# Optimization experiments

Measured on AMD Instinct MI355X. Metric: run time of the kernel, lower is better.

Reference implementation:

```python
import jax
import jax.numpy as jnp
from jax import lax
import numpy as np

D_MODEL = 4096
BATCH = 4
SEQ = 2048
DEPTH = 1
DEC_BATCH = 128
DEC_SEQ = 8

GLA_WIDTH = D_MODEL // 2
GLA_HEADS = 4
GLA_DK = GLA_WIDTH // 2 // GLA_HEADS
GLA_DV = GLA_WIDTH // GLA_HEADS
GLA_QK = GLA_HEADS * GLA_DK
GLA_GATE_RANK = 16
GLA_TAU = 16.0
GLA_CHUNK = 64
RWKV_WIDTH = D_MODEL // 2
RWKV_HEAD = 64
RWKV_HEADS = RWKV_WIDTH // RWKV_HEAD
RWKV_W_LORA = 96
RWKV_A_LORA = 96
RWKV_G_LORA = 256
RWKV_SIZES = (RWKV_WIDTH, RWKV_W_LORA, RWKV_WIDTH, RWKV_WIDTH, RWKV_A_LORA, RWKV_G_LORA)
RWKV_COLS = sum(RWKV_SIZES)
RWKV_SPLITS = tuple(int(s) for s in np.cumsum(RWKV_SIZES)[:-1])
GN_EPS = 64e-5
IN_SIZES = (GLA_QK, GLA_QK, GLA_WIDTH, GLA_GATE_RANK, GLA_WIDTH, RWKV_COLS, D_MODEL, D_MODEL)
IN_TOTAL = sum(IN_SIZES)
IN_SPLITS = tuple(int(s) for s in np.cumsum(IN_SIZES)[:-1])
D_FF = 11008
CONV_W = 3
P_DIM = 256
EPS = 1e-6


def rmsnorm(x, gain):
    xf = x.astype(jnp.float32)
    y = xf * lax.rsqrt(jnp.mean(xf * xf, axis=-1, keepdims=True) + EPS)
    return (y * gain.astype(jnp.float32)).astype(x.dtype)


def gla_chunked(q, k, v, log_a, s0):
    B, L, H, _ = q.shape
    c = min(GLA_CHUNK, L)
    n = -(-L // c)
    pad = n * c - L

    def blocks(t):
        t = jnp.pad(t, ((0, 0), (0, pad), (0, 0), (0, 0)))
        return t.reshape(B, n, c, H, t.shape[-1]).transpose(1, 0, 3, 2, 4)

    causal = jnp.tril(jnp.ones((c, c), dtype=bool))

    def step(S, blk):
        qb, kb, vb, ab = blk
        b = jnp.cumsum(ab, axis=2)
        b_end = b[:, :, -1:, :]
        qd = qb * jnp.exp(b)
        kd = kb * jnp.exp(-b)
        att = jnp.where(causal, jnp.einsum('bhtd,bhsd->bhts', qd, kd), 0.0)
        o = jnp.einsum('bhts,bhsv->bhtv', att, vb) + jnp.einsum('bhtd,bhdv->bhtv', qd, S)
        S = S * jnp.exp(b_end[:, :, 0, :, None]) + jnp.einsum('bhsd,bhsv->bhdv', kb * jnp.exp(b_end - b), vb)
        return S, o

    S, o = lax.scan(step, s0.astype(jnp.float32), (blocks(q), blocks(k), blocks(v), blocks(log_a)))
    o = o.transpose(1, 0, 3, 2, 4).reshape(B, n * c, H, -1)[:, :L]
    return o, S


def rwkv7_scan(r, w, k, v, kk, a, s0):
    def step(S, inp):
        r_t, w_t, k_t, v_t, kk_t, a_t = inp
        sa = jnp.einsum('bhvk,bhk->bhv', S, -kk_t)
        S = (S * w_t[:, :, None, :] + sa[..., None] * (kk_t * a_t)[:, :, None, :]
             + v_t[..., None] * k_t[:, :, None, :])
        return S, jnp.einsum('bhvk,bhk->bhv', S, r_t)

    xs = tuple(jnp.swapaxes(t, 0, 1) for t in (r, w, k, v, kk, a))
    S, o = lax.scan(step, s0.astype(jnp.float32), xs)
    return jnp.swapaxes(o, 0, 1), S


def layer(x, p, s_gla, s_rwkv, s_shift, s_conv,
          w_in, w_alpha2, b_alpha, gla_norm, w_branch_a,
          mu_shift, w0, w_decay2, a0, w_iclr2, w_gate2, k_k, k_a, r_k, ln_x_w, ln_x_b, w_branch_b,
          w_out, g_pre_mix, g_post_mix, g_pre_ffn, g_post_ffn,
          w_up, conv_w, conv_b, w_down, g_pe, w_pe_gate, w_pe):
    B, L, _ = x.shape
    f32 = jnp.float32
    h = rmsnorm(x, g_pre_mix)
    proj = h @ w_in
    q, k, v, za, zg, zr, gate_a, gate_b = jnp.split(proj, IN_SPLITS, axis=-1)

    q = q.reshape(B, L, GLA_HEADS, GLA_DK).astype(f32) * (GLA_DK ** -0.5)
    k = k.reshape(B, L, GLA_HEADS, GLA_DK).astype(f32)
    v = v.reshape(B, L, GLA_HEADS, GLA_DV).astype(f32)
    log_a = (jax.nn.log_sigmoid((za @ w_alpha2 + b_alpha).astype(f32)) / GLA_TAU).reshape(B, L, GLA_HEADS, GLA_DK)
    o_a, s_gla_new = gla_chunked(q, k, v, log_a, s_gla)
    o_a = o_a * lax.rsqrt(jnp.mean(o_a * o_a, axis=-1, keepdims=True) + EPS) * gla_norm.astype(f32)
    o_a = o_a.reshape(B, L, GLA_WIDTH).astype(x.dtype) * jax.nn.silu(zg)
    y_a = o_a @ w_branch_a

    prev = jnp.concatenate([s_shift[:, None, :].astype(zr.dtype), zr[:, :-1]], axis=1)
    zs = zr + (prev - zr) * mu_shift
    new_shift = zr[:, -1]
    r, xw, kr, vr, xa, xg = jnp.split(zs, RWKV_SPLITS, axis=-1)
    w_log = -jax.nn.softplus(-(w0 + jnp.tanh(xw) @ w_decay2).astype(f32)) - 0.5
    decay = jnp.exp(-jnp.exp(w_log))
    a = jax.nn.sigmoid((a0 + xa @ w_iclr2).astype(f32))
    g = jax.nn.sigmoid(xg) @ w_gate2
    kr = kr.astype(f32)

    def heads(t):
        return t.reshape(B, L, RWKV_HEADS, RWKV_HEAD)

    kk = heads(kr * k_k.astype(f32))
    kk = kk / jnp.maximum(jnp.sqrt(jnp.sum(kk * kk, axis=-1, keepdims=True)), 1e-12)
    kr = kr * (1.0 + (a - 1.0) * k_a.astype(f32))
    rh, kh, vh = heads(r.astype(f32)), heads(kr), heads(vr.astype(f32))
    o_b, s_rwkv_new = rwkv7_scan(rh, heads(decay), kh, vh, kk, heads(a), s_rwkv)
    mu = jnp.mean(o_b, axis=-1, keepdims=True)
    var = jnp.mean(jnp.square(o_b - mu), axis=-1, keepdims=True)
    o_b = ((o_b - mu) * lax.rsqrt(var + GN_EPS)).reshape(B, L, RWKV_WIDTH) * ln_x_w + ln_x_b
    bonus = jnp.sum(rh * kh * r_k.astype(f32), axis=-1, keepdims=True) * vh
    o_b = o_b + bonus.reshape(B, L, RWKV_WIDTH)
    y_b = (o_b.astype(x.dtype) * g) @ w_branch_b

    mixed = jax.nn.sigmoid(gate_a) * y_a + jax.nn.sigmoid(gate_b) * y_b
    x = x + rmsnorm(mixed @ w_out, g_post_mix)

    hf = rmsnorm(x, g_pre_ffn)
    up_g, up_v = jnp.split(hf @ w_up, 2, axis=-1)
    gpad = jnp.concatenate([s_conv.astype(up_g.dtype), up_g], axis=1)
    conv = conv_b + gpad[:, 0:L] * conv_w[0]
    for j in range(1, CONV_W):
        conv = conv + gpad[:, j:j + L] * conv_w[j]
    new_conv = gpad[:, L:]
    f = (jax.nn.gelu(conv) * up_v) @ w_down
    x = x + rmsnorm(f, g_post_ffn)

    x = x + jax.nn.sigmoid(rmsnorm(x, g_pe) @ w_pe_gate) * (p.astype(x.dtype) @ w_pe)
    return x, s_gla_new, s_rwkv_new, new_shift, new_conv


def setup_inputs(seed: int = 0) -> dict:
    key = jax.random.key(seed)
    ks = iter(jax.random.split(key, 48))
    f32 = jnp.float32

    def nrm(shape, scale):
        return jax.random.normal(next(ks), shape, f32) * scale

    def unif(shape, lo, hi):
        return jax.random.uniform(next(ks), shape, f32, lo, hi)

    def gain(n):
        return 1.0 + nrm((DEPTH, n), 0.02)

    return {
        'x_prompt': nrm((BATCH, SEQ, D_MODEL), 1.0),
        'x_sample': nrm((DEC_BATCH, DEC_SEQ, D_MODEL), 1.0),
        'state_gla': nrm((DEPTH, DEC_BATCH, GLA_HEADS, GLA_DK, GLA_DV), 0.5),
        'state_rwkv': nrm((DEPTH, DEC_BATCH, RWKV_HEADS, RWKV_HEAD, RWKV_HEAD), 0.3),
        'state_shift': nrm((DEPTH, DEC_BATCH, RWKV_COLS), 1.0),
        'state_ffn_conv': nrm((DEPTH, DEC_BATCH, CONV_W - 1, D_FF), 1.0),
        'p_prompt': nrm((DEPTH, BATCH, SEQ, P_DIM), 1.0),
        'p_sample': nrm((DEPTH, DEC_BATCH, DEC_SEQ, P_DIM), 1.0),
        'w_in': nrm((DEPTH, D_MODEL, IN_TOTAL), D_MODEL ** -0.5),
        'w_alpha2': nrm((DEPTH, GLA_GATE_RANK, GLA_QK), GLA_GATE_RANK ** -0.5),
        'b_alpha': unif((DEPTH, GLA_QK), -1.0, 4.0),
        'gla_norm': gain(GLA_DV),
        'w_branch_a': nrm((DEPTH, GLA_WIDTH, D_MODEL), GLA_WIDTH ** -0.5),
        'mu_shift': unif((DEPTH, RWKV_COLS), 0.0, 1.0),
        'w0': unif((DEPTH, RWKV_WIDTH), -4.0, 1.0),
        'w_decay2': nrm((DEPTH, RWKV_W_LORA, RWKV_WIDTH), 0.1),
        'a0': nrm((DEPTH, RWKV_WIDTH), 0.1),
        'w_iclr2': nrm((DEPTH, RWKV_A_LORA, RWKV_WIDTH), RWKV_A_LORA ** -0.5),
        'w_gate2': nrm((DEPTH, RWKV_G_LORA, RWKV_WIDTH), RWKV_G_LORA ** -0.5),
        'k_k': 0.85 + nrm((DEPTH, RWKV_WIDTH), 0.02),
        'k_a': gain(RWKV_WIDTH),
        'r_k': nrm((DEPTH, RWKV_HEADS, RWKV_HEAD), 0.1),
        'ln_x_w': gain(RWKV_WIDTH),
        'ln_x_b': nrm((DEPTH, RWKV_WIDTH), 0.02),
        'w_branch_b': nrm((DEPTH, RWKV_WIDTH, D_MODEL), RWKV_WIDTH ** -0.5),
        'w_out': nrm((DEPTH, D_MODEL, D_MODEL), D_MODEL ** -0.5),
        'g_pre_mix': gain(D_MODEL),
        'g_post_mix': gain(D_MODEL),
        'g_pre_ffn': gain(D_MODEL),
        'g_post_ffn': gain(D_MODEL),
        'w_up': nrm((DEPTH, D_MODEL, 2 * D_FF), D_MODEL ** -0.5),
        'conv_w': nrm((DEPTH, CONV_W, D_FF), CONV_W ** -0.5),
        'conv_b': nrm((DEPTH, D_FF), 0.02),
        'w_down': nrm((DEPTH, D_FF, D_MODEL), D_FF ** -0.5),
        'g_pe': gain(D_MODEL),
        'w_pe_gate': nrm((DEPTH, D_MODEL, D_MODEL), D_MODEL ** -0.5),
        'w_pe': nrm((DEPTH, P_DIM, D_MODEL), P_DIM ** -0.5),
    }


def reference(x_prompt, x_sample, state_gla, state_rwkv, state_shift, state_ffn_conv, p_prompt, p_sample,
              w_in, w_alpha2, b_alpha, gla_norm, w_branch_a,
              mu_shift, w0, w_decay2, a0, w_iclr2, w_gate2, k_k, k_a, r_k, ln_x_w, ln_x_b, w_branch_b,
              w_out, g_pre_mix, g_post_mix, g_pre_ffn, g_post_ffn,
              w_up, conv_w, conv_b, w_down, g_pe, w_pe_gate, w_pe):
    params = (w_in, w_alpha2, b_alpha, gla_norm, w_branch_a,
              mu_shift, w0, w_decay2, a0, w_iclr2, w_gate2, k_k, k_a, r_k, ln_x_w, ln_x_b, w_branch_b,
              w_out, g_pre_mix, g_post_mix, g_pre_ffn, g_post_ffn,
              w_up, conv_w, conv_b, w_down, g_pe, w_pe_gate, w_pe)
    yp, ys = x_prompt, x_sample
    gla_p, rwkv_p, shift_p, conv_p = [], [], [], []
    gla_s, rwkv_s, shift_s, conv_s = [], [], [], []
    for i in range(DEPTH):
        lp = tuple(t[i] for t in params)
        z_gla = jnp.zeros((BATCH, GLA_HEADS, GLA_DK, GLA_DV), jnp.float32)
        z_rwkv = jnp.zeros((BATCH, RWKV_HEADS, RWKV_HEAD, RWKV_HEAD), jnp.float32)
        z_shift = jnp.zeros((BATCH, RWKV_COLS), x_prompt.dtype)
        z_conv = jnp.zeros((BATCH, CONV_W - 1, D_FF), x_prompt.dtype)
        yp, sg, sr, ss, sc = layer(yp, p_prompt[i], z_gla, z_rwkv, z_shift, z_conv, *lp)
        gla_p.append(sg); rwkv_p.append(sr); shift_p.append(ss); conv_p.append(sc)
        ys, sg, sr, ss, sc = layer(ys, p_sample[i], state_gla[i], state_rwkv[i], state_shift[i],
                                   state_ffn_conv[i], *lp)
        gla_s.append(sg); rwkv_s.append(sr); shift_s.append(ss); conv_s.append(sc)
    return (yp, ys,
            jnp.stack(gla_p), jnp.stack(rwkv_p), jnp.stack(shift_p), jnp.stack(conv_p),
            jnp.stack(gla_s), jnp.stack(rwkv_s), jnp.stack(shift_s), jnp.stack(conv_s))
```

## Files before the change

kernel.hip:

```cpp
#include <hip/hip_runtime.h>
#include <cstdio>
#include <cstdint>
#ifndef MK_ONE_LAUNCH
#define MK_ONE_LAUNCH 1
#endif
namespace pg8 {
#define PG8_LAS __attribute__((address_space(3)))
typedef unsigned short bf16_t;
typedef short bf16x8 __attribute__((ext_vector_type(8)));
typedef float f32x4 __attribute__((ext_vector_type(4)));
typedef unsigned u32x4 __attribute__((ext_vector_type(4)));
constexpr int BM = 256, BK = 64, HALF = 128, HTB = HALF * BK * 2  , STAGE_BYTES = 8 * HTB, NXCD = 8, WGM = 8;

__host__ __device__ __forceinline__ int lds_byte(int r, int c) { const int st = (r >> 4) * 2 + (c >> 5), rr = r & 15, cc = c & 31, ob = rr * 64 + cc * 2; return st * 1024 + (ob ^ (((ob >> 9) & 1) << 5)); }
__host__ __device__ __forceinline__ void stage_rc(int b, int& R, int& C) { const int st = b / 1024, sb = b % 1024, swz = sb ^ (((sb >> 9) & 1) << 5); R = (st >> 1) * 16 + swz / 64; C = (st & 1) * 32 + (swz % 64) / 2; }
__host__ __device__ __forceinline__ int perm32(int rho) { const int n = rho >> 4, i = rho & 15; return 8 * (i >> 2) + 4 * n + (i & 3); }

struct Unit { int pm, pn, k0, nt, part; };
struct Gemm { const bf16_t* A; const bf16_t* Bt; int M, N, K; const bf16_t* A2; const bf16_t* Bt2; };

struct StaticOrder {
    int nM, nN, nwg, G, c, ntk, lim;
    __host__ __device__ __forceinline__ void init(int M, int N, int K, int G_, int c_) { nM = M / BM; nN = N / BM; nwg = nM * nN; G = G_; c = c_; ntk = K / BK; lim = nwg; }
    __host__ __device__ __forceinline__ bool next(int i, Unit& u) const { const long L = (long)i * G + c; if (L >= lim) return false; tile(L, u); return true; }
// ... 688 lines not shown
}
struct RwSet { v4u fa0, fa1, fr0, fr1, fn, fx, fm, fs0, fs1, fs2, fs3; f32x4 g0, g1, g2, g3; v2u vt; };
__device__ __forceinline__ void rw_load(RwSet& S, const unsigned char* arr1, const unsigned char* arr2, size_t uc, int lane, int ws) {
    const unsigned char* p1 = arr1 + uc * RW_A1 + lane * 16; const unsigned char* p2 = arr2 + uc * RW_A2; const int r16 = lane & 15, q = lane >> 4;
    S.fa0 = *(const v4u*)p1; S.fa1 = *(const v4u*)(p1 + 1024); S.fr0 = *(const v4u*)(p1 + 2048); S.fr1 = *(const v4u*)(p1 + 3072); S.fn = *(const v4u*)(p1 + 4096); S.fx = *(const v4u*)(p1 + 5120); S.fm = *(const v4u*)(p1 + 6144);
    S.fs0 = *(const v4u*)(p2 + lane * 16); S.fs1 = *(const v4u*)(p2 + 1024 + lane * 16); S.fs2 = *(const v4u*)(p2 + 2048 + lane * 16); S.fs3 = *(const v4u*)(p2 + 3072 + lane * 16);
    const unsigned char* gp = p2 + 4096 + 16 * q; S.g0 = *(const f32x4*)gp; S.g1 = *(const f32x4*)(gp + 64); S.g2 = *(const f32x4*)(gp + 128); S.g3 = *(const f32x4*)(gp + 192);
    S.vt = *(const v2u*)(p2 + 4352 + (16 * ws + r16) * 32 + 8 * q);
}
__device__ __forceinline__ bf16x8v rw_bc(unsigned a, unsigned b, unsigned c, unsigned d) { v4u t; t.x = a; t.y = b; t.z = c; t.w = d; return __builtin_bit_cast(bf16x8v, t); }
typedef __bf16 rw_bf2 __attribute__((ext_vector_type(2)));
__device__ __forceinline__ unsigned cvt_pk_bf16(float lo, float hi) { const pg8::f32x2 v = {lo, hi}; return __builtin_bit_cast(unsigned, __builtin_convertvector(v, rw_bf2)); }
__device__ __forceinline__ void rw_step(const RwSet& S, f32x4 (&H)[4], float* ob) {
    const bf16x8v hb0 = rw_bc(cvt_pk_bf16(H[0][0], H[0][1]), cvt_pk_bf16(H[0][2], H[0][3]), cvt_pk_bf16(H[1][0], H[1][1]), cvt_pk_bf16(H[1][2], H[1][3]));
    const bf16x8v hb1 = rw_bc(cvt_pk_bf16(H[2][0], H[2][1]), cvt_pk_bf16(H[2][2], H[2][3]), cvt_pk_bf16(H[3][0], H[3][1]), cvt_pk_bf16(H[3][2], H[3][3]));
    const f32x4 z = {0.f, 0.f, 0.f, 0.f};
    f32x4 Y = __builtin_amdgcn_mfma_f32_16x16x32_bf16(__builtin_bit_cast(bf16x8v, S.fa0), hb0, z, 0, 0, 0);
    Y = __builtin_amdgcn_mfma_f32_16x16x32_bf16(__builtin_bit_cast(bf16x8v, S.fa1), hb1, Y, 0, 0, 0);
    Y = __builtin_amdgcn_mfma_f32_16x16x32_bf16(__builtin_bit_cast(bf16x8v, S.fn), rw_bc(0u, 0u, S.vt.x, S.vt.y), Y, 0, 0, 0);
    const f32x4 U = __builtin_amdgcn_mfma_f32_16x16x32_bf16(__builtin_bit_cast(bf16x8v, S.fx), rw_bc(cvt_pk_bf16(Y[0], Y[1]), cvt_pk_bf16(Y[2], Y[3]), 0u, 0u), z, 0, 0, 0);
    const bf16x8v ub = rw_bc(cvt_pk_bf16(U[0], U[1]), cvt_pk_bf16(U[2], U[3]), S.vt.x, S.vt.y);
    f32x4 O = __builtin_amdgcn_mfma_f32_16x16x32_bf16(__builtin_bit_cast(bf16x8v, S.fr0), hb0, z, 0, 0, 0);
    O = __builtin_amdgcn_mfma_f32_16x16x32_bf16(__builtin_bit_cast(bf16x8v, S.fr1), hb1, O, 0, 0, 0);
    O = __builtin_amdgcn_mfma_f32_16x16x32_bf16(__builtin_bit_cast(bf16x8v, S.fm), ub, O, 0, 0, 0);
    H[0] = __builtin_amdgcn_mfma_f32_16x16x32_bf16(__builtin_bit_cast(bf16x8v, S.fs0), ub, H[0] * S.g0, 0, 0, 0);
    H[1] = __builtin_amdgcn_mfma_f32_16x16x32_bf16(__builtin_bit_cast(bf16x8v, S.fs1), ub, H[1] * S.g1, 0, 0, 0);
    H[2] = __builtin_amdgcn_mfma_f32_16x16x32_bf16(__builtin_bit_cast(bf16x8v, S.fs2), ub, H[2] * S.g2, 0, 0, 0);
    H[3] = __builtin_amdgcn_mfma_f32_16x16x32_bf16(__builtin_bit_cast(bf16x8v, S.fs3), ub, H[3] * S.g3, 0, 0, 0);
    ob[0] = O[0]; ob[2048] = O[1]; ob[4096] = O[2]; ob[6144] = O[3];
}
__device__ __forceinline__ void rwkv_chunk_scan(int lane, int ws, const unsigned char* arr1, const unsigned char* arr2, int bh, float* Sout, float* OB) {
    const int r16 = lane & 15, q = lane >> 4, b = bh >> 5, h = bh & 31;
    f32x4 H[4];
#pragma unroll
    for (int i = 0; i < 4; ++i) H[i] = (f32x4){0.f, 0.f, 0.f, 0.f};
    const size_t uc0 = (size_t)bh * RW_NCH;
    float* ob = OB + (size_t)(b * SEQ + 4 * q) * 2048 + h * 64 + 16 * ws + r16;
    RwSet A, B, C; rw_load(A, arr1, arr2, uc0, lane, ws); rw_load(B, arr1, arr2, uc0 + 1, lane, ws);
    static_assert(RW_NCH % 3 == 2, "loop below: groups of three chunks, then two");
    for (int c = 0; c < RW_NCH - 2; c += 3) {
        rw_load(C, arr1, arr2, uc0 + c + 2, lane, ws);
        rw_step(A, H, ob + (size_t)c * 16 * 2048);
        rw_load(A, arr1, arr2, uc0 + c + 3, lane, ws);
        rw_step(B, H, ob + (size_t)(c + 1) * 16 * 2048);
        rw_load(B, arr1, arr2, uc0 + c + 4, lane, ws);
        rw_step(C, H, ob + (size_t)(c + 2) * 16 * 2048);
    }
    rw_step(A, H, ob + (size_t)(RW_NCH - 2) * 16 * 2048);
    rw_step(B, H, ob + (size_t)(RW_NCH - 1) * 16 * 2048);
#pragma unroll
    for (int kt = 0; kt < 4; ++kt) *(f32x4*)(Sout + (16 * ws + r16) * 64 + 16 * kt + 4 * q) = H[kt];
}

__device__ __forceinline__ bf16x8v ldfrag(const bf16* p) { return *(const bf16x8v*)p; }
__device__ __forceinline__ void gla_prep_unit(Frame& F, const bf16* proj, const bf16* L1, const float* b_alpha, bf16* QD, bf16* KDDT, bf16* VT, bf16* ATT, float* EB, int ci, int h) {
    constexpr int LS = 264, VLS = 520;
    LAS bf16* qd_s = (LAS bf16*)F.lds; LAS bf16* kd_s = qd_s + 64 * LS; LAS bf16* kdd_s = kd_s + 64 * LS; LAS float* tot = (LAS float*)(kdd_s + 64 * LS);
    LAS bf16* v_s = (LAS bf16*)F.lds;
    int tid_ = F.tid; asm volatile("" : "+v"(tid_));
    const int tid = tid_, lane = tid & 63, w = F.wave, dg = tid & 31, ts = tid >> 5, m0 = (ci >> 5) * SEQ + (ci & 31) * 64, u = ci * 4 + h;
    v4u l1v[4], qv[4], kv[4], vv[8];
#pragma unroll
    for (int i = 0; i < 4; ++i) { const size_t m = (size_t)(m0 + 4 * ts + i); l1v[i] = *(const v4u*)(L1 + m * NL1 + h * 256 + 8 * dg);
        qv[i] = *(const v4u*)(proj + m * NPROJ + CQ + h * 256 + 8 * dg); kv[i] = *(const v4u*)(proj + m * NPROJ + CK + h * 256 + 8 * dg); }
    float ba[8]; { const f32x4 b0 = *(const f32x4*)(b_alpha + h * 256 + 8 * dg), b1 = *(const f32x4*)(b_alpha + h * 256 + 8 * dg + 4); ba[0] = b0.x; ba[1] = b0.y; ba[2] = b0.z; ba[3] = b0.w; ba[4] = b1.x; ba[5] = b1.y; ba[6] = b1.z; ba[7] = b1.w; }
    __syncthreads();
    float bt[4][8];
    { float run[8];
#pragma unroll
      for (int e = 0; e < 8; ++e) run[e] = 0.f;
#pragma unroll
      for (int i = 0; i < 4; ++i) { const unsigned xw[4] = {l1v[i].x, l1v[i].y, l1v[i].z, l1v[i].w};
#pragma unroll
          for (int e = 0; e < 8; ++e) { const float x = ((e & 1) ? bfhi(xw[e >> 1]) : bflo(xw[e >> 1])) + ba[e]; run[e] += -(fmaxf(-x, 0.f) + __logf(1.0f + __expf(-fabsf(x)))) * 0.0625f; bt[i][e] = run[e]; }
          __builtin_amdgcn_sched_barrier(0); }
      *(LAS f32x4*)(tot + ts * 256 + 8 * dg) = (f32x4){run[0], run[1], run[2], run[3]}; *(LAS f32x4*)(tot + ts * 256 + 8 * dg + 4) = (f32x4){run[4], run[5], run[6], run[7]}; }
    WG_BAR();
    float off[8], be[8];
#pragma unroll
    for (int e = 0; e < 8; ++e) { off[e] = 0.f; be[e] = 0.f; }
#pragma unroll
    for (int s = 0; s < 16; ++s) { const f32x4 a = *(const LAS f32x4*)(tot + s * 256 + 8 * dg), b = *(const LAS f32x4*)(tot + s * 256 + 8 * dg + 4); const float t8[8] = {a.x, a.y, a.z, a.w, b.x, b.y, b.z, b.w}; const bool pre = s < ts;
#pragma unroll
        for (int e = 0; e < 8; ++e) { be[e] += t8[e]; off[e] += pre ? t8[e] : 0.f; } }
    if (ts == 0) { *(f32x4*)(EB + (size_t)u * 256 + 8 * dg) = (f32x4){__expf(be[0]), __expf(be[1]), __expf(be[2]), __expf(be[3])}; *(f32x4*)(EB + (size_t)u * 256 + 8 * dg + 4) = (f32x4){__expf(be[4]), __expf(be[5]), __expf(be[6]), __expf(be[7])}; }
#pragma unroll
    for (int i = 0; i < 4; ++i) { const int t = 4 * ts + i; const unsigned qw[4] = {qv[i].x, qv[i].y, qv[i].z, qv[i].w}, kw[4] = {kv[i].x, kv[i].y, kv[i].z, kv[i].w};
        float qd[8], kd[8], kdd[8];
#pragma unroll
        for (int e = 0; e < 8; ++e) { const float b = bt[i][e] + off[e], q = (e & 1) ? bfhi(qw[e >> 1]) : bflo(qw[e >> 1]), k = (e & 1) ? bfhi(kw[e >> 1]) : bflo(kw[e >> 1]);
            qd[e] = q * 0.0625f * __expf(b); kd[e] = k * __expf(-b); kdd[e] = k * __expf(be[e] - b); }
        v4u oq, ok, okk; oq.x = pk2(qd[0], qd[1]); oq.y = pk2(qd[2], qd[3]); oq.z = pk2(qd[4], qd[5]); oq.w = pk2(qd[6], qd[7]);
        ok.x = pk2(kd[0], kd[1]); ok.y = pk2(kd[2], kd[3]); ok.z = pk2(kd[4], kd[5]); ok.w = pk2(kd[6], kd[7]);
        okk.x = pk2(kdd[0], kdd[1]); okk.y = pk2(kdd[2], kdd[3]); okk.z = pk2(kdd[4], kdd[5]); okk.w = pk2(kdd[6], kdd[7]);
        *(v4u*)(QD + (size_t)(m0 + t) * 1024 + h * 256 + 8 * dg) = oq;
        *(LAS v4u*)(qd_s + t * LS + 8 * dg) = oq; *(LAS v4u*)(kd_s + t * LS + 8 * dg) = ok; *(LAS v4u*)(kdd_s + t * LS + 8 * dg) = okk;
        __builtin_amdgcn_sched_barrier(0); }
    WG_BAR();
#pragma unroll
    for (int i = 0; i < 8; ++i) { const int p = tid + 512 * i; vv[i] = *(const v4u*)(proj + (size_t)(m0 + (p >> 6)) * NPROJ + CV + h * 512 + 8 * (p & 63)); }
    {
        const int d = tid & 255, half = tid >> 8; unsigned kp[16];
#pragma unroll
        for (int i = 0; i < 32; ++i) { const unsigned x = kdd_s[(32 * half + i) * LS + d]; if (i & 1) kp[i >> 1] |= x << 16; else kp[i >> 1] = x; }
        v4u* kd4 = (v4u*)(KDDT + ((size_t)u * 256 + d) * 64 + 32 * half);
#pragma unroll
// ... 63 lines not shown
        GP_LOAD(PA, c + 1);
        const int m0 = b * SEQ + c * 64;
        bf16x8v Bv[4][2], Akd[2][2]; f32x4 ebv[2];
#pragma unroll
        for (int vt = 0; vt < 4; ++vt)
#pragma unroll
            for (int ks = 0; ks < 2; ++ks) Bv[vt][ks] = *(const LAS bf16x8v*)(VTs + (16 * vt + r) * PS + ks * 32 + 8 * q);
#pragma unroll
        for (int dt = 0; dt < 2; ++dt) {
#pragma unroll
            for (int ks = 0; ks < 2; ++ks) Akd[dt][ks] = *(const LAS bf16x8v*)(KDs + (32 * w + 16 * dt + r) * PS + ks * 32 + 8 * q);
            ebv[dt] = *(const LAS f32x4*)(EBs + 32 * w + 16 * dt + 4 * q); }
        bf16x8v Aatt[2], Bo[2][2];
#pragma unroll
        for (int ks = 0; ks < 2; ++ks) { Aatt[ks] = *(const LAS bf16x8v*)(ATs + (16 * tt + r) * PS + ks * 32 + 8 * q);
#pragma unroll
            for (int vi = 0; vi < 2; ++vi) Bo[vi][ks] = *(const LAS bf16x8v*)(VTs + (16 * (vt0 + vi) + r) * PS + ks * 32 + 8 * q); }
        f32x4 oacc[2];
#pragma unroll
        for (int vi = 0; vi < 2; ++vi) { const int vt = vt0 + vi; f32x4 acc = {0.f, 0.f, 0.f, 0.f};
#pragma unroll
            for (int ks = 0; ks < 2; ++ks) acc = __builtin_amdgcn_mfma_f32_16x16x32_bf16(Bo[vi][ks], Aatt[ks], acc, 0, 0, 0);
#pragma unroll
            for (int ks = 0; ks < 8; ++ks) { const bf16x8v sfr = *(const LAS bf16x8v*)(ST + (16 * vt + r) * LS + ks * 32 + 8 * q), aq = *(const LAS bf16x8v*)(QDs + (16 * tt + r) * LS + ks * 32 + 8 * q);
                acc = __builtin_amdgcn_mfma_f32_16x16x32_bf16(sfr, aq, acc, 0, 0, 0); }
            oacc[vi] = acc; }
#pragma unroll
        for (int vi = 0; vi < 2; ++vi) *(f32x4*)(OA + (size_t)(m0 + 16 * tt + r) * 2048 + h * 512 + vs * 64 + 16 * (vt0 + vi) + 4 * q) = oacc[vi];
        WG_BAR();
#pragma unroll
        for (int dt = 0; dt < 2; ++dt)
#pragma unroll
            for (int vt = 0; vt < 4; ++vt) { f32x4 a = Sacc[dt][vt] * ebv[dt];
#pragma unroll
                for (int ks = 0; ks < 2; ++ks) a = __builtin_amdgcn_mfma_f32_16x16x32_bf16(Akd[dt][ks], Bv[vt][ks], a, 0, 0, 0);
                Sacc[dt][vt] = a; v2u o; o.x = pk2(a[0], a[1]); o.y = pk2(a[2], a[3]);
                *(LAS v2u*)(ST + (16 * vt + r) * LS + 32 * w + 16 * dt + 4 * q) = o; }
        GP_STAGE(PA);
        WG_BAR();
    }
#undef GP_LOAD
#undef GP_STAGE
#pragma unroll
    for (int dt = 0; dt < 2; ++dt)
#pragma unroll
        for (int vt = 0; vt < 4; ++vt)
#pragma unroll
            for (int j = 0; j < 4; ++j) gla_p[((size_t)(b * 4 + h) * 256 + 32 * w + 16 * dt + 4 * q + j) * 512 + vs * 64 + 16 * vt + r] = Sacc[dt][vt][j];
}

__device__ __forceinline__ void gla_sample_unit(Frame& F, const bf16* proj, const float* LA, float* OA, const float* S0g, float* Sog, int b, int h) {
    LAS float* qdT = (LAS float*)F.lds; LAS float* kddT = qdT + 2048; LAS float* kd = kddT + 2048; LAS float* eb = kd + 2048; LAS float* att = eb + 256; LAS float* ored = att + 64;
    const int tid = F.tid, lane = F.lane, w = F.wave, m0 = TP + b * DSEQ;
    const int vq = tid & 127, dg = tid >> 7, v0 = 4 * vq;
    const float* S0 = S0g + ((size_t)(b * 4 + h) * 256 + 64 * dg) * 512 + v0; float* So = Sog + ((size_t)(b * 4 + h) * 256 + 64 * dg) * 512 + v0;
    v2u vraw[8]; f32x4 s0[8], s1[8];
#pragma unroll
    for (int t = 0; t < 8; ++t) vraw[t] = *(const v2u*)(proj + (size_t)(m0 + t) * NPROJ + CV + h * 512 + v0);
#pragma unroll
    for (int i = 0; i < 8; ++i) s0[i] = *(const f32x4*)(S0 + (size_t)i * 512);
    WG_BAR();
    if (tid < 256) { const int d = tid; float bt[8]; float bc = 0.f;
#pragma unroll
        for (int t = 0; t < 8; ++t) { bc += LA[(size_t)(m0 + t) * 1024 + h * 256 + d]; bt[t] = bc; }
#pragma unroll
        for (int t = 0; t < 8; ++t) { const bf16* pr = proj + (size_t)(m0 + t) * NPROJ + h * 256 + d; const float q = bf2f(pr[CQ]) * 0.0625f, k = bf2f(pr[CK]);
            qdT[d * 8 + t] = q * __expf(bt[t]); kd[t * 256 + d] = k * __expf(-bt[t]); kddT[d * 8 + t] = k * __expf(bc - bt[t]); }
        eb[d] = __expf(bc); }
    WG_BAR();
    {
#pragma unroll
        for (int s = 0; s < 8; ++s) { float p = 0.f;
#pragma unroll
            for (int i = 0; i < 4; ++i) { const int d = lane + 64 * i; p += qdT[d * 8 + w] * kd[s * 256 + d]; }
            p = wave_sum(p); if (lane == 0) att[w * 8 + s] = (s <= w) ? p : 0.f; }
    }
    WG_BAR();
    f32x4 vv[8], o[8];
#pragma unroll
    for (int t = 0; t < 8; ++t) { const v2u x = vraw[t]; vv[t] = (f32x4){bflo(x.x), bfhi(x.x), bflo(x.y), bfhi(x.y)}; }
#pragma unroll
    for (int t = 0; t < 8; ++t) { f32x4 s = {0.f, 0.f, 0.f, 0.f};
        if (dg == 0) {
#pragma unroll
            for (int uu = 0; uu < 8; ++uu) s += att[t * 8 + uu] * vv[uu]; }
        o[t] = s; }
#pragma unroll 1
    for (int db = 0; db < 64; db += 8) {
        { const int dn = db + 8 < 64 ? db + 8 : db;
#pragma unroll
          for (int i = 0; i < 8; ++i) s1[i] = *(const f32x4*)(S0 + (size_t)(dn + i) * 512); }
#pragma unroll
        for (int i = 0; i < 8; ++i) { const int d = 64 * dg + db + i;
            const f32x4 q0 = *(const LAS f32x4*)(qdT + d * 8), q1 = *(const LAS f32x4*)(qdT + d * 8 + 4), k0 = *(const LAS f32x4*)(kddT + d * 8), k1 = *(const LAS f32x4*)(kddT + d * 8 + 4);
            o[0] += q0.x * s0[i]; o[1] += q0.y * s0[i]; o[2] += q0.z * s0[i]; o[3] += q0.w * s0[i]; o[4] += q1.x * s0[i]; o[5] += q1.y * s0[i]; o[6] += q1.z * s0[i]; o[7] += q1.w * s0[i];
            f32x4 sn = s0[i] * eb[d];
            sn += k0.x * vv[0]; sn += k0.y * vv[1]; sn += k0.z * vv[2]; sn += k0.w * vv[3]; sn += k1.x * vv[4]; sn += k1.y * vv[5]; sn += k1.z * vv[6]; sn += k1.w * vv[7];
            *(f32x4*)(So + (size_t)(db + i) * 512) = sn; }
#pragma unroll
        for (int i = 0; i < 8; ++i) s0[i] = s1[i];
    }
#pragma unroll
    for (int t = 0; t < 8; ++t) *(LAS f32x4*)(ored + (dg * 8 + t) * 512 + v0) = o[t];
    WG_BAR();
#pragma unroll
    for (int i = 0; i < 2; ++i) { const int idx = tid + 512 * i, t = idx >> 7, v4 = (idx & 127) * 4;
        const f32x4 s = (*(const LAS f32x4*)(ored + (0 * 8 + t) * 512 + v4) + *(const LAS f32x4*)(ored + (1 * 8 + t) * 512 + v4)) + (*(const LAS f32x4*)(ored + (2 * 8 + t) * 512 + v4) + *(const LAS f32x4*)(ored + (3 * 8 + t) * 512 + v4));
        *(f32x4*)(OA + (size_t)(m0 + t) * 2048 + h * 512 + v4) = s; }
}

__device__ __forceinline__ float sum16(float x) {
    x += dpp_f(x, 0); x += dpp_f(x, 1); x += dpp_f(x, 2);
    const int v = __builtin_bit_cast(int, x); x += __builtin_bit_cast(float, __builtin_amdgcn_update_dpp(v, v, 0x140, 0xF, 0xF, false));
    return x;
}
__device__ __forceinline__ f32x4 bf4(v2u w) { return (f32x4){bflo(w.x), bfhi(w.x), bflo(w.y), bfhi(w.y)}; }
struct P4In { v2u r, k, v, rp, kp, vp; f32x4 l1d, l1i, la; };
__device__ __forceinline__ P4In p4_load(const bf16* PROJ, const bf16* L1, int it, int lane) {
    const int m = it >> 3, hq = it & 7, c0 = hq * 256 + 4 * lane; const SeqPos sp = seqpos(m); const bf16* pr = PROJ + (size_t)m * NPROJ + c0;
    P4In x; x.r = *(const v2u*)(pr + CR); x.k = *(const v2u*)(pr + CKR); x.v = *(const v2u*)(pr + CVR);
    const bf16* pq = sp.t > 0 ? pr - NPROJ : pr;
    x.rp = *(const v2u*)(pq + CR); x.kp = *(const v2u*)(pq + CKR); x.vp = *(const v2u*)(pq + CVR);
    const bf16* l = L1 + (size_t)m * NL1 + c0; x.l1d = bf4(*(const v2u*)(l + 1024)); x.l1i = bf4(*(const v2u*)(l + 3072)); x.la = bf4(*(const v2u*)(l));
    return x;
}
struct P4Par { f32x4 mur, muk, muv, a0, w0, kk, ka, rk, ba; };
__device__ __forceinline__ void p4_compute(const P4In& x, const P4Par& P, const float* sshift, unsigned char* SCAN, float* BONUS, float* LA, int it, int lane) {
    const int m = it >> 3, hq = it & 7, c0 = hq * 256 + 4 * lane, h = 4 * hq + (lane >> 4), cl = lane & 15; const SeqPos sp = seqpos(m);
    f32x4 rp = bf4(x.rp), kp = bf4(x.kp), vp = bf4(x.vp);
    if (sp.t == 0) { if (sp.prm) { rp = (f32x4){0.f, 0.f, 0.f, 0.f}; kp = rp; vp = rp; }
        else { const float* sh = sshift + (size_t)sp.b * ZRC + c0; rp = *(const f32x4*)sh; kp = *(const f32x4*)(sh + 2144); vp = *(const f32x4*)(sh + 4192); } }
    const f32x4 z0 = bf4(x.r), z1 = bf4(x.k), z2 = bf4(x.v);
    const f32x4 r = z0 + (rp - z0) * P.mur, ksh = z1 + (kp - z1) * P.muk, vsh = z2 + (vp - z2) * P.muv;
    f32x4 a, dec, kk, k2; float ss = 0.f, bs = 0.f;
#pragma unroll
    for (int e = 0; e < 4; ++e) { a[e] = sigmoidf_(P.a0[e] + x.l1i[e]); const float wl = -softplusf_(-(P.w0[e] + x.l1d[e])) - 0.5f; dec[e] = __expf(-__expf(wl));
        kk[e] = ksh[e] * P.kk[e]; ss += kk[e] * kk[e]; k2[e] = ksh[e] * (1.0f + (a[e] - 1.0f) * P.ka[e]); bs += r[e] * k2[e] * P.rk[e]; }
    const float inv = 1.0f / fmaxf(sqrtf(sum16(ss)), 1e-12f); bs = sum16(bs);
    kk = kk * inv;
    unsigned char* rb = SCAN + ((size_t)m * 32 + h) * SCAN_REC; const f32x4 nk = -kk, ka = kk * a;
    *(f32x4*)(rb + 16 * cl) = dec;
    v2u t; t.x = pk2(r[0], r[1]); t.y = pk2(r[2], r[3]); *(v2u*)(rb + 256 + 8 * cl) = t;
    t.x = pk2(k2[0], k2[1]); t.y = pk2(k2[2], k2[3]); *(v2u*)(rb + 384 + 8 * cl) = t;
    t.x = pk2(nk[0], nk[1]); t.y = pk2(nk[2], nk[3]); *(v2u*)(rb + 512 + 8 * cl) = t;
    t.x = pk2(ka[0], ka[1]); t.y = pk2(ka[2], ka[3]); *(v2u*)(rb + 640 + 8 * cl) = t;
    t.x = pk2(vsh[0], vsh[1]); t.y = pk2(vsh[2], vsh[3]); *(v2u*)(rb + 768 + 8 * cl) = t;
    if (cl == 0) BONUS[m * 32 + h] = bs;
    if (hq < 4) { f32x4 la;
#pragma unroll
        for (int e = 0; e < 4; ++e) la[e] = -softplusf_(-(x.la[e] + P.ba[e])) * 0.0625f;
        *(f32x4*)(LA + (size_t)m * 1024 + c0) = la; }
}
struct P6In { f32x4 ob; v2u v, g; float bonus; };
__device__ __forceinline__ P6In p6_load(const float* OB, const unsigned char* SCAN, const float* BONUS, const bf16* Gb, int it, int lane) {
    const int m = it >> 3, hq = it & 7, c0 = hq * 256 + 4 * lane, h = 4 * hq + (lane >> 4), cl = lane & 15;
    P6In x; x.ob = *(const f32x4*)(OB + (size_t)m * 2048 + c0); x.v = *(const v2u*)(SCAN + ((size_t)m * 32 + h) * SCAN_REC + 768 + 8 * cl); x.g = *(const v2u*)(Gb + (size_t)m * 2048 + c0); x.bonus = BONUS[m * 32 + h];
    return x;
// ... 92 lines not shown
    bf16* MIXED = (bf16*)(out + O_Y);
    float* Y = out + O_Y;

    if (IN(0)) {
        LAS float* scr = (LAS float*)(F.lds + F.wave * 16384);
        constexpr int I0 = 64 * (NPROJ / 32), I8 = 4 * 64;
#define P0_DESC(it_) ((it_) < I0 ? TrDesc{args.in[I_WIN], WT_IN, D, 20944, NPROJ / 32, (it_), true} : TrDesc{args.in[I_WGATE2], WG, 256, 2048, 2048 / 32, (it_) - I0, false})
        {   float ta[32], tb[32]; int it = F.gw;
            if (it < I0 + I8) { TrDesc da = P0_DESC(it), db = da; tr_load(da, ta, F.lane);
                for (; it < I0 + I8; it += 2 * F.NGW) {
                    const int i1 = it + F.NGW, i2 = it + 2 * F.NGW; const bool h1 = i1 < I0 + I8, h2 = i2 < I0 + I8;
                    if (h1) { db = P0_DESC(i1); tr_load(db, tb, F.lane); }
                    tr_finish(da, ta, scr, F.lane);
                    if (h2) { da = P0_DESC(i2); tr_load(da, ta, F.lane); }
                    if (h1) tr_finish(db, tb, scr, F.lane);
                } }
        }
#undef P0_DESC
        for (int e0 = F.vcu * NT + F.tid; e0 < NL1 * 256; e0 += 10 * F.G * NT) {
            float v[10];
#pragma unroll
            for (int j = 0; j < 10; ++j) { const int e = e0 + j * F.G * NT, k = e / NL1, n = e - k * NL1; const float* src = nullptr;
                if (e < NL1 * 256) {
                    if (n < 1024) { if (k < 16) src = args.in[I_WALPHA2] + k * 1024 + n; }
                    else if (n < 3072) { if (k >= 16 && k < 112) src = args.in[I_WDECAY2] + (k - 16) * 2048 + (n - 1024); }
                    else { if (k >= 112 && k < 208) src = args.in[I_WICLR2] + (k - 112) * 2048 + (n - 3072); } }
                v[j] = src ? *src : 0.f; }
#pragma unroll
            for (int j = 0; j < 10; ++j) { const int e = e0 + j * F.G * NT, k = e / NL1, n = e - k * NL1; if (e < NL1 * 256) WL1[n * 256 + k] = (bf16)f2bf(v[j]); }
        }
        for (int m = F.gw; m < T; m += F.NGW) {
            rms_row_bf16(xrow(args, m), args.in[I_GPREMIX], H + (size_t)m * D, F.lane);
            const float* pr = m < TP ? args.in[I_PP] + (size_t)m * 256 : args.in[I_PS] + (size_t)(m - TP) * 256;
            const f32x4 pv = *((const f32x4*)pr + F.lane); v2u w; w.x = pk2(pv.x, pv.y); w.y = pk2(pv.z, pv.w); *((v2u*)(PB + (size_t)m * 256) + F.lane) = w;
        }
    }
    SEAM(0);
    if (IN(1)) { run_gemm(F, H, WT_IN, T, NPROJ, D, FStoreBf16{PROJ, NPROJ});
        if (F.G == 256) { constexpr int rem = ((T / 256) * (NPROJ / 256)) % 256; const int c = (int)blockIdx.x;
            if (c >= rem) {
#pragma unroll 1
                for (int k = 0; k < NT1; ++k) late_chunk(F, args, ws, NTB * TAILB + k * 120 + c - rem); } }
    }
    SEAM(1);
    if (IN(2)) {
        const float* mu = args.in[I_MU];
        for (int m = F.gw; m < T; m += F.NGW) {
            const SeqPos sp = seqpos(m); const bf16* pr = PROJ + (size_t)m * NPROJ; const bf16* pp = pr - NPROJ;
            const float* sh = args.in[I_SSHIFT] + (size_t)sp.b * ZRC;
            for (int c = F.lane; c < 256; c += 64) {
                float val = 0.f;
                if (c < 16) val = bf2f(pr[CSM + c]);
                else if (c < 208) { const int oz = c < 112 ? 2048 + (c - 16) : 6240 + (c - 112); const float z = bf2f(pr[CSM + c]);
                    const float prev = sp.t > 0 ? bf2f(pp[CSM + c]) : (sp.prm ? 0.f : sh[oz]); const float zs = z + (prev - z) * mu[oz]; val = c < 112 ? 1.0f - 2.0f * __builtin_amdgcn_rcpf(1.0f + __builtin_amdgcn_exp2f(zs * 2.8853900817779268f)) : zs; }
                AL1[(size_t)m * 256 + c] = (bf16)f2bf(val);
                { const int oz = 6336 + c; const float z = bf2f(pr[CXG + c]); const float prev = sp.t > 0 ? bf2f(pp[CXG + c]) : (sp.prm ? 0.f : sh[oz]);
                  const float zs = z + (prev - z) * mu[oz]; AG[(size_t)m * 256 + c] = (bf16)f2bf(sigmoidf_(zs)); }
            }
            if (sp.t == sp.L - 1) { float* so = out + (sp.prm ? O_SHIFT_P : O_SHIFT_S) + (size_t)sp.b * ZRC;
                for (int oz = F.lane; oz < ZRC; oz += 64) so[oz] = bf2f(pr[zr_col(oz)]); }
        }
    }
    SEAM(2);
    if (IN(3)) {
        run_gemm(F, AL1, WL1, T, NL1, 256, FStoreBf16{L1, NL1});
        run_gemm(F, AG, WG, T, 2048, 256, FStoreBf16{Gb, 2048});
    }
    SEAM(3);
    if (IN(4)) {
        {
            const int hq = F.gw & 7, c0 = hq * 256 + 4 * F.lane; const float* mu = args.in[I_MU];
            P4Par P; P.mur = *(const f32x4*)(mu + c0); P.muk = *(const f32x4*)(mu + 2144 + c0); P.muv = *(const f32x4*)(mu + 4192 + c0);
            P.a0 = *(const f32x4*)(args.in[I_A0] + c0); P.w0 = *(const f32x4*)(args.in[I_W0] + c0); P.kk = *(const f32x4*)(args.in[I_KK] + c0); P.ka = *(const f32x4*)(args.in[I_KA] + c0);
            P.rk = *(const f32x4*)(args.in[I_RK] + c0); P.ba = *(const f32x4*)(args.in[I_BALPHA] + (c0 & 1023));
            if (F.G == 256) {
                const int g = F.vcu;
#pragma unroll 1
                for (int i = 0; i < 36; i += 2) { const int ma = i < 32 ? 32 * g + i : TP + 4 * g + (i - 32), ita = ma * 8 + hq, itb = ita + 8;
                    const P4In xa = p4_load(PROJ, L1, ita, F.lane), xb = p4_load(PROJ, L1, itb, F.lane);
                    p4_compute(xa, P, args.in[I_SSHIFT], SCAN, BONUS, LA, ita, F.lane);
                    p4_compute(xb, P, args.in[I_SSHIFT], SCAN, BONUS, LA, itb, F.lane); }
                asm volatile("s_waitcnt vmcnt(0)" ::: "memory");
                LAS unsigned char* wl = F.lds + F.wave * 16384;
#pragma unroll 1
                for (int k = 0; k < 8; ++k) { const int h = 4 * hq + (k & 3), mb = 32 * g + 16 * (k >> 2), b = mb >> 11, c = (mb & 2047) >> 4; const size_t uc = (size_t)(b * 32 + h) * RW_NCH + c;
                    rwkv_prep_unit(wl, F.lane, SCAN, mb, h, ws + WS_RW1 + uc * RW_A1, ws + WS_RW2 + uc * RW_A2); }
            } else
            for (int it = F.gw; it < T * 8; it += 2 * F.NGW) {
                const int it2 = it + F.NGW; const bool has2 = it2 < T * 8;
                const P4In xa = p4_load(PROJ, L1, it, F.lane), xb = p4_load(PROJ, L1, has2 ? it2 : it, F.lane);
                p4_compute(xa, P, args.in[I_SSHIFT], SCAN, BONUS, LA, it, F.lane);
                if (has2) p4_compute(xb, P, args.in[I_SSHIFT], SCAN, BONUS, LA, it2, F.lane);
            }
        }
        for (int uu = F.vcu; uu < 512; uu += F.G) gla_prep_unit(F, PROJ, L1, args.in[I_BALPHA], QDg, KDDTg, VTg, ATTg, EBg, uu >> 2, uu & 3);
    }
    SEAM(4);
    if (IN(5)) {
        const int g = F.vcu;
        if (g < 256) { const int u = g >> 1;
            if ((g & 1) == 0) {
                if (F.G == 256) { if ((g & 3) == 0) { const int bh = (g >> 2) * 2 + (F.wave >> 2);
                        rwkv_chunk_scan(F.lane, F.wave & 3, ws + WS_RW1, ws + WS_RW2, bh, out + O_RWKV_P + (size_t)bh * 4096, OB); } }
                else { const int b = u >> 5, h = u & 31; rwkv_unit<0>(F, SCAN, b * SEQ, SEQ, h, nullptr, out + O_RWKV_P + (size_t)(b * 32 + h) * 4096, OB); } }
            else { const int b = u >> 5, h = (u >> 3) & 3, vs = u & 7; gla_prompt_unit(F, QDg, KDDTg, VTg, ATTg, EBg, OA, out + O_GLA_P, b, h, vs); } }
        for (;;) {
            __syncthreads();
            if (F.tid == 0) MISC[0] = atomicAdd(ctl + CW_QUEUE, 1u);
            __syncthreads();
            const unsigned q = MISC[0];
            const bool tails = F.G == 256; const unsigned nq = tails ? (unsigned)(NLATE_CHUNKS - NTB * TAILB - TAIL1) : (unsigned)NLATE_CHUNKS;
            if (q >= 512u + nq + 1024u) break;
            if (q < 512u) { gla_sample_unit(F, PROJ, LA, OA, args.in[I_SGLA], out + O_GLA_S, (int)(q >> 2), (int)(q & 3)); }
            else if (q < 512u + nq) { int ch = (int)q - 512; if (tails) ch += NTB * TAILB + TAIL1;
                late_chunk(F, args, ws, ch); }
            else { const int u4 = (int)(q - 512u - nq), u = u4 * 4, b = u >> 5, h = u & 31;
                rwkv_unit<4>(F, SCAN, TP + b * DSEQ, DSEQ, h, args.in[I_SRWKV] + (size_t)u * 4096, out + O_RWKV_S + (size_t)u * 4096, OB); }
        }
    }
    SEAM(5);
    if (IN(6)) {
        {   const int hq = F.gw & 7, c0 = hq * 256 + 4 * F.lane;
            const f32x4 lnw = *(const f32x4*)(args.in[I_LNXW] + c0), lnb = *(const f32x4*)(args.in[I_LNXB] + c0);
            for (int it = F.gw; it < T * 8; it += 2 * F.NGW) {
                const int it2 = it + F.NGW; const bool has2 = it2 < T * 8;
                const P6In xa = p6_load(OB, SCAN, BONUS, Gb, it, F.lane), xb = p6_load(OB, SCAN, BONUS, Gb, has2 ? it2 : it, F.lane);
                p6_compute(xa, lnw, lnb, OBP, it, F.lane);
                if (has2) p6_compute(xb, lnw, lnb, OBP, it2, F.lane);
            }
        }
        for (int idx = F.gw; idx < T * 4; idx += F.NGW) {
            const int m = idx >> 2, h = idx & 3; const float* op = OA + (size_t)m * 2048 + h * 512 + F.lane * 8;
            const f32x4 o0 = *(const f32x4*)op, o1 = *(const f32x4*)(op + 4);
            const float ss = wave_sum((o0.x * o0.x + o0.y * o0.y) + (o0.z * o0.z + o0.w * o0.w) + (o1.x * o1.x + o1.y * o1.y) + (o1.z * o1.z + o1.w * o1.w));
            const float rs = __builtin_amdgcn_rsqf(ss * (1.f / 512.f) + 1e-6f);
            const f32x4 g0 = *(const f32x4*)(args.in[I_GLANORM] + F.lane * 8), g1 = *(const f32x4*)(args.in[I_GLANORM] + F.lane * 8 + 4);
            const v4u zg = *(const v4u*)(PROJ + (size_t)m * NPROJ + CZG + h * 512 + F.lane * 8);
            const float z[8] = {bflo(zg.x), bfhi(zg.x), bflo(zg.y), bfhi(zg.y), bflo(zg.z), bfhi(zg.z), bflo(zg.w), bfhi(zg.w)};
            const float o[8] = {o0.x * g0.x, o0.y * g0.y, o0.z * g0.z, o0.w * g0.w, o1.x * g1.x, o1.y * g1.y, o1.z * g1.z, o1.w * g1.w};
            float y[8];
#pragma unroll
            for (int i = 0; i < 8; ++i) y[i] = o[i] * rs * z[i] * sigmoidf_(z[i]);
            v4u w; w.x = pk2(y[0], y[1]); w.y = pk2(y[2], y[3]); w.z = pk2(y[4], y[5]); w.w = pk2(y[6], y[7]);
            *(v4u*)(OAP + (size_t)m * 2048 + h * 512 + F.lane * 8) = w;
        }
    }
    SEAM(6);
    if (IN(7)) {
        const int cblk = (int)blockIdx.x; const bool tails = F.G == 256;
        run_gemm_chain(F, OAP, WT_BRA, OBP, WT_BRB, T, D, 2048, FBranch{PROJ, MIXED});
        if (tails && cblk >= 64) {
#pragma unroll 1
            for (int k = 0; k < NTB; ++k) late_chunk(F, args, ws, k * TAILB + cblk - 64); }
    }
    SEAM(7);
    if (IN(8)) { run_gemm_split(F, MIXED, WT_OUT, T, D, D, FStoreF32Split{MO, D, MOS, TP, (size_t)TS * D, (bf16*)MO}); }
// ... 103 lines not shown
```

Baseline: 5.503 ms.

## Stage RWKV chunk-scan operands through LDS with async global_load_lds ring buffer

Replaces the register-prefetched RWKV prompt chunk scan with a version that streams each chunk's operands into a four-slot LDS ring using global_load_lds. Loads run three chunks ahead, with vmcnt waits and workgroup barriers between chunks. This aims to hide global latency and cut register pressure in the serial scan, at the cost of a barrier per chunk and extra LDS traffic. It also moves the GLA sample unit's V and state loads after the attention phase to shorten register live ranges, replacing WG_BAR with __syncthreads. It also swaps a fast exp2/rcp tanh for tanhf.

```diff
diff --git a/kernel.hip b/kernel.hip
--- a/kernel.hip
+++ b/kernel.hip
@@ -764,6 +764,54 @@
     for (int kt = 0; kt < 4; ++kt) *(f32x4*)(Sout + (16 * ws + r16) * 64 + 16 * kt + 4 * q) = H[kt];
 }
 
+constexpr int RWL_PAIR = 13824, RWL_SLOT = 2 * RWL_PAIR, RWL_DUM = 4 * RWL_SLOT;
+__device__ __forceinline__ void rwkv_chunk_scan_lds(Frame& F, const unsigned char* arr1, const unsigned char* arr2, int bh0, float* SoutBase, float* OB) {
+    const int lane = F.lane, w = F.wave, ws = w & 3, pr = w >> 2, bh = bh0 + pr, r16 = lane & 15, q = lane >> 4, b = bh >> 5, h = bh & 31;
+    LAS unsigned char* L = F.lds;
+    f32x4 H[4];
+#pragma unroll
+    for (int i = 0; i < 4; ++i) H[i] = (f32x4){0.f, 0.f, 0.f, 0.f};
+    const size_t uc0 = (size_t)bh * RW_NCH;
+    float* ob = OB + (size_t)(b * SEQ + 4 * q) * 2048 + h * 64 + 16 * ws + r16;
+    const unsigned char* gsrc[4]; int ldst[4];
+#pragma unroll
+    for (int i = 0; i < 4; ++i) { const int p = ws + 4 * i;
+        if (p < 7) { gsrc[i] = arr1 + uc0 * RW_A1 + p * 1024 + lane * 16; ldst[i] = pr * RWL_PAIR + p * 1024; }
+        else if (p < 11) { gsrc[i] = arr2 + uc0 * RW_A2 + (p - 7) * 1024 + lane * 16; ldst[i] = pr * RWL_PAIR + p * 1024; }
+        else if (p < 13) { gsrc[i] = arr2 + uc0 * RW_A2 + 4352 + (p - 11) * 1024 + lane * 16; ldst[i] = pr * RWL_PAIR + 11520 + (p - 11) * 1024; }
+        else if (p == 13) { gsrc[i] = arr2 + uc0 * RW_A2 + 4096 + lane * 4; ldst[i] = pr * RWL_PAIR + 11264; }
+        else { gsrc[i] = arr1 + uc0 * RW_A1 + lane * 16; ldst[i] = RWL_DUM; } }
+    const bool gc4 = ws == 1;
+#define RWL_ISSUE(cc) do { const int c_ = (cc) < RW_NCH ? (cc) : RW_NCH - 1; const int so_ = ((cc) & 3) * RWL_SLOT; \
+        _Pragma("unroll") for (int i = 0; i < 3; ++i) { const size_t st_ = (size_t)c_ * ((ws + 4 * i) < 7 ? RW_A1 : RW_A2); \
+            __builtin_amdgcn_global_load_lds((const unsigned*)(gsrc[i] + st_), (LAS unsigned*)(L + (ldst[i] == RWL_DUM ? RWL_DUM : so_ + ldst[i])), 16, 0, 0); } \
+        { const size_t st_ = (size_t)c_ * ((ws + 12) < 14 ? RW_A2 : RW_A1); \
+          if (gc4) __builtin_amdgcn_global_load_lds((const unsigned*)(gsrc[3] + st_), (LAS unsigned*)(L + so_ + ldst[3]), 4, 0, 0); \
+          else __builtin_amdgcn_global_load_lds((const unsigned*)(gsrc[3] + st_), (LAS unsigned*)(L + (ldst[3] == RWL_DUM ? RWL_DUM : so_ + ldst[3])), 16, 0, 0); } } while (0)
+    __syncthreads();
+    RWL_ISSUE(0); RWL_ISSUE(1); RWL_ISSUE(2);
+#pragma unroll 1
+    for (int c = 0; c < RW_NCH; ++c) {
+        if (c < 3) asm volatile("s_waitcnt vmcnt(8)" ::: "memory"); else asm volatile("s_waitcnt vmcnt(20)" ::: "memory");
+        __builtin_amdgcn_s_barrier(); asm volatile("" ::: "memory");
+        RWL_ISSUE(c + 3);
+        const LAS unsigned char* S_ = L + (c & 3) * RWL_SLOT + pr * RWL_PAIR;
+        RwSet A;
+        A.fa0 = *(const LAS v4u*)(S_ + lane * 16); A.fa1 = *(const LAS v4u*)(S_ + 1024 + lane * 16); A.fr0 = *(const LAS v4u*)(S_ + 2048 + lane * 16); A.fr1 = *(const LAS v4u*)(S_ + 3072 + lane * 16);
+        A.fn = *(const LAS v4u*)(S_ + 4096 + lane * 16); A.fx = *(const LAS v4u*)(S_ + 5120 + lane * 16); A.fm = *(const LAS v4u*)(S_ + 6144 + lane * 16);
+        A.fs0 = *(const LAS v4u*)(S_ + 7168 + lane * 16); A.fs1 = *(const LAS v4u*)(S_ + 8192 + lane * 16); A.fs2 = *(const LAS v4u*)(S_ + 9216 + lane * 16); A.fs3 = *(const LAS v4u*)(S_ + 10240 + lane * 16);
+        A.g0 = *(const LAS f32x4*)(S_ + 11264 + 16 * q); A.g1 = *(const LAS f32x4*)(S_ + 11264 + 64 + 16 * q); A.g2 = *(const LAS f32x4*)(S_ + 11264 + 128 + 16 * q); A.g3 = *(const LAS f32x4*)(S_ + 11264 + 192 + 16 * q);
+        A.vt = *(const LAS v2u*)(S_ + 11520 + (16 * ws + r16) * 32 + 8 * q);
+        asm volatile("s_waitcnt lgkmcnt(0)" ::: "memory");
+        rw_step(A, H, ob + (size_t)c * 16 * 2048);
+    }
+#undef RWL_ISSUE
+    asm volatile("s_waitcnt vmcnt(0)" ::: "memory"); __builtin_amdgcn_s_barrier();
+    float* Sout = SoutBase + (size_t)bh * 4096;
+#pragma unroll
+    for (int kt = 0; kt < 4; ++kt) *(f32x4*)(Sout + (16 * ws + r16) * 64 + 16 * kt + 4 * q) = H[kt];
+}
+
 __device__ __forceinline__ bf16x8v ldfrag(const bf16* p) { return *(const bf16x8v*)p; }
 __device__ __forceinline__ void gla_prep_unit(Frame& F, const bf16* proj, const bf16* L1, const float* b_alpha, bf16* QD, bf16* KDDT, bf16* VT, bf16* ATT, float* EB, int ci, int h) {
     constexpr int LS = 264, VLS = 520;
@@ -933,14 +981,7 @@
 __device__ __forceinline__ void gla_sample_unit(Frame& F, const bf16* proj, const float* LA, float* OA, const float* S0g, float* Sog, int b, int h) {
     LAS float* qdT = (LAS float*)F.lds; LAS float* kddT = qdT + 2048; LAS float* kd = kddT + 2048; LAS float* eb = kd + 2048; LAS float* att = eb + 256; LAS float* ored = att + 64;
     const int tid = F.tid, lane = F.lane, w = F.wave, m0 = TP + b * DSEQ;
-    const int vq = tid & 127, dg = tid >> 7, v0 = 4 * vq;
-    const float* S0 = S0g + ((size_t)(b * 4 + h) * 256 + 64 * dg) * 512 + v0; float* So = Sog + ((size_t)(b * 4 + h) * 256 + 64 * dg) * 512 + v0;
-    v2u vraw[8]; f32x4 s0[8], s1[8];
-#pragma unroll
-    for (int t = 0; t < 8; ++t) vraw[t] = *(const v2u*)(proj + (size_t)(m0 + t) * NPROJ + CV + h * 512 + v0);
-#pragma unroll
-    for (int i = 0; i < 8; ++i) s0[i] = *(const f32x4*)(S0 + (size_t)i * 512);
-    WG_BAR();
+    __syncthreads();
     if (tid < 256) { const int d = tid; float bt[8]; float bc = 0.f;
 #pragma unroll
         for (int t = 0; t < 8; ++t) { bc += LA[(size_t)(m0 + t) * 1024 + h * 256 + d]; bt[t] = bc; }
@@ -948,7 +989,7 @@
         for (int t = 0; t < 8; ++t) { const bf16* pr = proj + (size_t)(m0 + t) * NPROJ + h * 256 + d; const float q = bf2f(pr[CQ]) * 0.0625f, k = bf2f(pr[CK]);
             qdT[d * 8 + t] = q * __expf(bt[t]); kd[t * 256 + d] = k * __expf(-bt[t]); kddT[d * 8 + t] = k * __expf(bc - bt[t]); }
         eb[d] = __expf(bc); }
-    WG_BAR();
+    __syncthreads();
     {
 #pragma unroll
         for (int s = 0; s < 8; ++s) { float p = 0.f;
@@ -956,16 +997,21 @@
             for (int i = 0; i < 4; ++i) { const int d = lane + 64 * i; p += qdT[d * 8 + w] * kd[s * 256 + d]; }
             p = wave_sum(p); if (lane == 0) att[w * 8 + s] = (s <= w) ? p : 0.f; }
     }
-    WG_BAR();
+    __syncthreads();
+    const int vq = tid & 127, dg = tid >> 7, v0 = 4 * vq;
     f32x4 vv[8], o[8];
 #pragma unroll
-    for (int t = 0; t < 8; ++t) { const v2u x = vraw[t]; vv[t] = (f32x4){bflo(x.x), bfhi(x.x), bflo(x.y), bfhi(x.y)}; }
+    for (int t = 0; t < 8; ++t) { const v2u x = *(const v2u*)(proj + (size_t)(m0 + t) * NPROJ + CV + h * 512 + v0); vv[t] = (f32x4){bflo(x.x), bfhi(x.x), bflo(x.y), bfhi(x.y)}; }
 #pragma unroll
     for (int t = 0; t < 8; ++t) { f32x4 s = {0.f, 0.f, 0.f, 0.f};
         if (dg == 0) {
 #pragma unroll
             for (int uu = 0; uu < 8; ++uu) s += att[t * 8 + uu] * vv[uu]; }
         o[t] = s; }
+    const float* S0 = S0g + ((size_t)(b * 4 + h) * 256 + 64 * dg) * 512 + v0; float* So = Sog + ((size_t)(b * 4 + h) * 256 + 64 * dg) * 512 + v0;
+    f32x4 s0[8], s1[8];
+#pragma unroll
+    for (int i = 0; i < 8; ++i) s0[i] = *(const f32x4*)(S0 + (size_t)i * 512);
 #pragma unroll 1
     for (int db = 0; db < 64; db += 8) {
         { const int dn = db + 8 < 64 ? db + 8 : db;
@@ -983,7 +1029,7 @@
     }
 #pragma unroll
     for (int t = 0; t < 8; ++t) *(LAS f32x4*)(ored + (dg * 8 + t) * 512 + v0) = o[t];
-    WG_BAR();
+    __syncthreads();
 #pragma unroll
     for (int i = 0; i < 2; ++i) { const int idx = tid + 512 * i, t = idx >> 7, v4 = (idx & 127) * 4;
         const f32x4 s = (*(const LAS f32x4*)(ored + (0 * 8 + t) * 512 + v4) + *(const LAS f32x4*)(ored + (1 * 8 + t) * 512 + v4)) + (*(const LAS f32x4*)(ored + (2 * 8 + t) * 512 + v4) + *(const LAS f32x4*)(ored + (3 * 8 + t) * 512 + v4));
@@ -1182,7 +1228,7 @@
                 float val = 0.f;
                 if (c < 16) val = bf2f(pr[CSM + c]);
                 else if (c < 208) { const int oz = c < 112 ? 2048 + (c - 16) : 6240 + (c - 112); const float z = bf2f(pr[CSM + c]);
-                    const float prev = sp.t > 0 ? bf2f(pp[CSM + c]) : (sp.prm ? 0.f : sh[oz]); const float zs = z + (prev - z) * mu[oz]; val = c < 112 ? 1.0f - 2.0f * __builtin_amdgcn_rcpf(1.0f + __builtin_amdgcn_exp2f(zs * 2.8853900817779268f)) : zs; }
+                    const float prev = sp.t > 0 ? bf2f(pp[CSM + c]) : (sp.prm ? 0.f : sh[oz]); const float zs = z + (prev - z) * mu[oz]; val = c < 112 ? tanhf(zs) : zs; }
                 AL1[(size_t)m * 256 + c] = (bf16)f2bf(val);
                 { const int oz = 6336 + c; const float z = bf2f(pr[CXG + c]); const float prev = sp.t > 0 ? bf2f(pp[CXG + c]) : (sp.prm ? 0.f : sh[oz]);
                   const float zs = z + (prev - z) * mu[oz]; AG[(size_t)m * 256 + c] = (bf16)f2bf(sigmoidf_(zs)); }
@@ -1230,8 +1276,8 @@
         const int g = F.vcu;
         if (g < 256) { const int u = g >> 1;
             if ((g & 1) == 0) {
-                if (F.G == 256) { if ((g & 3) == 0) { const int bh = (g >> 2) * 2 + (F.wave >> 2);
-                        rwkv_chunk_scan(F.lane, F.wave & 3, ws + WS_RW1, ws + WS_RW2, bh, out + O_RWKV_P + (size_t)bh * 4096, OB); } }
+                if (F.G == 256) { if ((g & 3) == 0)
+                        rwkv_chunk_scan_lds(F, ws + WS_RW1, ws + WS_RW2, (g >> 2) * 2, out + O_RWKV_P, OB); }
                 else { const int b = u >> 5, h = u & 31; rwkv_unit<0>(F, SCAN, b * SEQ, SEQ, h, nullptr, out + O_RWKV_P + (size_t)(b * 32 + h) * 4096, OB); } }
             else { const int b = u >> 5, h = (u >> 3) & 3, vs = u & 7; gla_prompt_unit(F, QDg, KDDTg, VTg, ATTg, EBg, OA, out + O_GLA_P, b, h, vs); } }
         for (;;) {
```

Result: no change. 5.451 ms (-0.9%).
